# Kernel optimization log

Hardware: AMD Instinct MI355X
Metric: run time of the kernel (lower is better)

The kernel has to match this reference:

```python
import jax
import jax.numpy as jnp
from jax import lax

D_MODEL = 2048
BATCH = 2
SEQ = 4096
DEPTH = 2

N_MIXERS = 2
ATT_HEADS = 16
ATT_HEAD_DIM = D_MODEL // ATT_HEADS
DILATED_PATTERNS = ((128, 1), (512, 4), (2048, 16))
ATT_BLOCK = 128
LSTM_HEADS = 4
LSTM_V_DIM = D_MODEL // LSTM_HEADS
LSTM_QK_DIM = LSTM_V_DIM // 2
LSTM_QK_WIDTH = LSTM_HEADS * LSTM_QK_DIM
LSTM_IN_WIDTH = 2 * LSTM_QK_WIDTH + 2 * D_MODEL + 2 * LSTM_HEADS
LSTM_CHUNK = 64
LSTM_CONV = 4
FFN_DIM = ((8 * D_MODEL // 3 + 255) // 256) * 256
FFN_CONV = 3
NORM_EPS = 1e-6


def rms_norm(x, g):
    xf = x.astype(jnp.float32)
    y = xf * lax.rsqrt(jnp.mean(xf * xf, axis=-1, keepdims=True) + NORM_EPS)
    return y * g.astype(jnp.float32)


def causal_dwconv(x, w, b):
    K = w.shape[0]
    S = x.shape[1]
    xp = jnp.pad(x, ((0, 0), (K - 1, 0), (0, 0)))
    y = b
    for j in range(K):
        y = y + w[j] * xp[:, j:j + S]
    return y


def dilated_branch(q, k, v, window, dil):
    B, H, S, hd = q.shape
    n_sub = -(-S // dil)
    nb = -(-n_sub // ATT_BLOCK)
    lp = nb * ATT_BLOCK
    pad = lp * dil - S

    def to_blocks(t):
        t = jnp.pad(t, ((0, 0), (0, 0), (0, pad), (0, 0)))
        t = t.reshape(B, H, lp, dil, hd).transpose(0, 1, 3, 2, 4)
        return t.reshape(B, H, dil, nb, ATT_BLOCK, hd)

    def with_prev(t):
        prev = jnp.pad(t[:, :, :, :-1], ((0, 0), (0, 0), (0, 0), (1, 0), (0, 0), (0, 0)))
        return jnp.concatenate([prev, t], axis=4)

    qb = to_blocks(q)
    kb = with_prev(to_blocks(k))
    vb = with_prev(to_blocks(v))
    s = jnp.einsum('bhrnid,bhrnjd->bhrnij', qb, kb)
    i = jnp.arange(ATT_BLOCK)[:, None]
    j = jnp.arange(2 * ATT_BLOCK)[None, :]
    dist = ATT_BLOCK + i - j
    band = (dist >= 0) & (dist <= window // dil)
    has_prev = (jnp.arange(nb) > 0)[:, None, None] | (j >= ATT_BLOCK)[None]
    valid = band[None] & has_prev
    s = jnp.where(valid, s, -jnp.inf)
    mx = jnp.max(s, axis=-1, keepdims=True)
    p = jnp.exp(s - mx)
    den = jnp.sum(p, axis=-1)
    o = jnp.einsum('bhrnij,bhrnjd->bhrnid', p, vb) / den[..., None]
    lse = mx[..., 0] + jnp.log(den)
    o = o.reshape(B, H, dil, lp, hd).transpose(0, 1, 3, 2, 4).reshape(B, H, lp * dil, hd)[:, :, :S]
    lse = lse.reshape(B, H, dil, lp).transpose(0, 1, 3, 2).reshape(B, H, lp * dil)[:, :, :S]
    return o, lse


def dilated_attention(x, norm_g, w_qkv, q_gain, k_gain, w_o):
    B, S, _ = x.shape
    h = rms_norm(x, norm_g).astype(x.dtype)
    z = (h @ w_qkv).reshape(B, S, 3, ATT_HEADS, ATT_HEAD_DIM)
    z = z.astype(jnp.float32).transpose(2, 0, 3, 1, 4)
    q = rms_norm(z[0], q_gain) * (ATT_HEAD_DIM ** -0.5)
    k = rms_norm(z[1], k_gain)
    v = z[2]
    outs = []
    lses = []
    for window, dil in DILATED_PATTERNS:
        o, l = dilated_branch(q, k, v, window, dil)
        outs.append(o)
        lses.append(l)
    wts = jax.nn.softmax(jnp.stack(lses), axis=0)
    o = jnp.einsum('gbhs,gbhsd->bshd', wts, jnp.stack(outs)).reshape(B, S, D_MODEL)
    return o.astype(x.dtype) @ w_o


def mlstm_mixer(x, norm_g, w_in, gate_bias, conv_w, conv_b, head_gain, w_out):
    B, S, _ = x.shape
    H, dk, dv, L = LSTM_HEADS, LSTM_QK_DIM, LSTM_V_DIM, LSTM_CHUNK
    QKW = LSTM_QK_WIDTH
    h = rms_norm(x, norm_g).astype(x.dtype)
    z = h @ w_in
    qk = jax.nn.silu(causal_dwconv(z[..., :2 * QKW], conv_w, conv_b)).astype(jnp.float32)
    q = qk[..., :QKW].reshape(B, S, H, dk).transpose(0, 2, 1, 3)
    k = qk[..., QKW:].reshape(B, S, H, dk).transpose(0, 2, 1, 3) * (dk ** -0.5)
    v = z[..., 2 * QKW:2 * QKW + D_MODEL].astype(jnp.float32).reshape(B, S, H, dv).transpose(0, 2, 1, 3)
    o_gate = jax.nn.sigmoid(z[..., 2 * QKW + D_MODEL:2 * QKW + 2 * D_MODEL].astype(jnp.float32))
    gates = (z[..., 2 * QKW + 2 * D_MODEL:].astype(jnp.float32) + gate_bias.astype(jnp.float32)).transpose(0, 2, 1)
    log_i = gates[:, :H]
    log_f = jax.nn.log_sigmoid(gates[:, H:])
    nc = S // L

    def chunks(t):
        return jnp.moveaxis(t.reshape((B, H, nc, L) + t.shape[3:]), 2, 0)

    causal = jnp.tril(jnp.ones((L, L), dtype=bool))

    def step(carry, inp):
        C, n, m = carry
        qc, kc, vc, lic, lfc = inp
        b = jnp.cumsum(lfc, axis=-1)
        D = jnp.where(causal, b[..., :, None] - b[..., None, :] + lic[..., None, :], -jnp.inf)
        g = b + m[..., None]
        m_t = jnp.maximum(g, jnp.max(D, axis=-1))
        P = jnp.exp(D - m_t[..., None])
        inter = jnp.exp(g - m_t)
        W = P * jnp.einsum('bhld,bhsd->bhls', qc, kc)
        num = inter[..., None] * jnp.einsum('bhld,bhde->bhle', qc, C) + jnp.einsum('bhls,bhse->bhle', W, vc)
        den = inter * jnp.einsum('bhld,bhd->bhl', qc, n) + jnp.sum(W, axis=-1)
        h_c = num / jnp.maximum(jnp.abs(den), jnp.exp(-m_t))[..., None]
        bL = b[..., -1]
        a = bL[..., None] - b + lic
        m_new = jnp.maximum(bL + m, jnp.max(a, axis=-1))
        decay = jnp.exp(bL + m - m_new)
        wts = jnp.exp(a - m_new[..., None])
        C_new = decay[..., None, None] * C + jnp.einsum('bhs,bhsd,bhse->bhde', wts, kc, vc)
        n_new = decay[..., None] * n + jnp.einsum('bhs,bhsd->bhd', wts, kc)
        return (C_new, n_new, m_new), h_c

    init = (jnp.zeros((B, H, dk, dv), jnp.float32), jnp.zeros((B, H, dk), jnp.float32), jnp.zeros((B, H), jnp.float32))
    _, hs = lax.scan(step, init, (chunks(q), chunks(k), chunks(v), chunks(log_i), chunks(log_f)))
    hs = jnp.moveaxis(hs, 0, 2).reshape(B, H, S, dv).transpose(0, 2, 1, 3)
    hs = rms_norm(hs, head_gain.reshape(H, dv)).reshape(B, S, D_MODEL) * o_gate
    return hs.astype(x.dtype) @ w_out


def conv_ffn(x, norm_g, w_up, conv_w, conv_b, w_down):
    h = rms_norm(x, norm_g).astype(x.dtype)
    u = causal_dwconv(h @ w_up, conv_w, conv_b)
    gate = u[..., :FFN_DIM]
    up = u[..., FFN_DIM:]
    return (jax.nn.silu(gate) * up) @ w_down


def setup_inputs(seed: int = 0) -> dict:
    key = jax.random.key(seed)
    ks = jax.random.split(key, 24)
    n_a = (DEPTH + 1) // 2
    n_b = DEPTH // 2
    res = (2 * DEPTH) ** -0.5
    f32 = jnp.float32

    def nrm(k, shape, scale):
        return scale * jax.random.normal(k, shape, f32)

    def gain(k, shape):
        return 1.0 + nrm(k, shape, 0.05)

    def conv_init(k, n, width, ch):
        ident = jnp.zeros((width, ch), f32).at[width - 1].set(1.0)
        return ident[None] + nrm(k, (n, width, ch), 0.3)

    x = jax.random.normal(ks[0], (BATCH, SEQ, D_MODEL), f32)
    lstm_gate_bias = jnp.concatenate([
        nrm(ks[8], (n_b, LSTM_HEADS), 0.1),
        jnp.linspace(3.0, 6.0, LSTM_HEADS, dtype=f32)[None] + nrm(ks[9], (n_b, LSTM_HEADS), 0.1)], axis=1)
    return {
        'x': x,
        'attn_norm': gain(ks[1], (n_a, D_MODEL)),
        'attn_w_qkv': nrm(ks[2], (n_a, D_MODEL, 3 * D_MODEL), D_MODEL ** -0.5),
        'attn_q_gain': gain(ks[3], (n_a, ATT_HEAD_DIM)),
        'attn_k_gain': gain(ks[4], (n_a, ATT_HEAD_DIM)),
        'attn_w_o': nrm(ks[5], (n_a, D_MODEL, D_MODEL), res * D_MODEL ** -0.5),
        'lstm_norm': gain(ks[6], (n_b, D_MODEL)),
        'lstm_w_in': nrm(ks[7], (n_b, D_MODEL, LSTM_IN_WIDTH), D_MODEL ** -0.5),
        'lstm_gate_bias': lstm_gate_bias,
        'lstm_conv_w': conv_init(ks[10], n_b, LSTM_CONV, 2 * LSTM_QK_WIDTH),
        'lstm_conv_b': nrm(ks[11], (n_b, 2 * LSTM_QK_WIDTH), 0.01),
        'lstm_head_gain': gain(ks[12], (n_b, D_MODEL)),
        'lstm_w_out': nrm(ks[13], (n_b, D_MODEL, D_MODEL), res * D_MODEL ** -0.5),
        'ffn_norm': gain(ks[14], (DEPTH, D_MODEL)),
        'ffn_w_up': nrm(ks[15], (DEPTH, D_MODEL, 2 * FFN_DIM), D_MODEL ** -0.5),
        'ffn_conv_w': conv_init(ks[16], DEPTH, FFN_CONV, 2 * FFN_DIM),
        'ffn_conv_b': nrm(ks[17], (DEPTH, 2 * FFN_DIM), 0.01),
        'ffn_w_down': nrm(ks[18], (DEPTH, FFN_DIM, D_MODEL), res * FFN_DIM ** -0.5),
    }


def reference(x, attn_norm, attn_w_qkv, attn_q_gain, attn_k_gain, attn_w_o,
              lstm_norm, lstm_w_in, lstm_gate_bias, lstm_conv_w, lstm_conv_b, lstm_head_gain, lstm_w_out,
              ffn_norm, ffn_w_up, ffn_conv_w, ffn_conv_b, ffn_w_down):
    for i in range(DEPTH):
        j = i // N_MIXERS
        if i % N_MIXERS == 0:
            x = x + dilated_attention(x, attn_norm[j], attn_w_qkv[j], attn_q_gain[j], attn_k_gain[j], attn_w_o[j])
        else:
            x = x + mlstm_mixer(x, lstm_norm[j], lstm_w_in[j], lstm_gate_bias[j], lstm_conv_w[j],
                                lstm_conv_b[j], lstm_head_gain[j], lstm_w_out[j])
        x = x + conv_ffn(x, ffn_norm[i], ffn_w_up[i], ffn_conv_w[i], ffn_conv_b[i], ffn_w_down[i])
    return x
```

## Files before the change

### kernel.hip

```cpp
#include <hip/hip_runtime.h>
#include <cstdio>
#include <cstdint>
#include <cstring>

namespace pg8 {
#define PG8_LAS __attribute__((address_space(3)))
typedef unsigned short bf16_t;
typedef short bf16x8 __attribute__((ext_vector_type(8)));
typedef float f32x4 __attribute__((ext_vector_type(4)));
typedef unsigned u32x4 __attribute__((ext_vector_type(4)));
constexpr int BM = 256, BK = 64, HALF = 128, HTB = HALF * BK * 2  , STAGE_BYTES = 8 * HTB, NXCD = 8, WGM = 8;

__host__ __device__ __forceinline__ int lds_byte(int r, int c) { const int st = (r >> 4) * 2 + (c >> 5), rr = r & 15, cc = c & 31, ob = rr * 64 + cc * 2; return st * 1024 + (ob ^ (((ob >> 9) & 1) << 5)); }
__host__ __device__ __forceinline__ void stage_rc(int b, int& R, int& C) { const int st = b / 1024, sb = b % 1024, swz = sb ^ (((sb >> 9) & 1) << 5); R = (st >> 1) * 16 + swz / 64; C = (st & 1) * 32 + (swz % 64) / 2; }
__host__ __device__ __forceinline__ int perm32(int rho) { const int n = rho >> 4, i = rho & 15; return 8 * (i >> 2) + 4 * n + (i & 3); }

struct Unit { int pm, pn; };
struct Gemm { const bf16_t* A; const bf16_t* Bt; int M, N, K; };

struct StaticOrder {
    int nM, nN, nwg, G, c;
    __host__ __device__ void init(int M, int N, int G_, int c_) { nM = M / BM; nN = N / BM; nwg = nM * nN; G = G_; c = c_; }
    __host__ __device__ void init_tiles(int nM_, int nN_, int G_, int c_) { nM = nM_; nN = nN_; nwg = nM * nN; G = G_; c = c_; }
    __host__ __device__ bool next(int i, Unit& u) const {
// ... 129 lines not shown
                    for (int n = 0; n < 2; ++n) *(PG8_LAS f32x4*)(tails + (((wid * 2 + ai) * 2 + (fr - 14)) * 2 + bj) * 32 + fq * 8 + n * 4) = acc[ai][bj][3][n];
        }
        const PG8_LAS float* rsl = tails + 2048 + 256 * ui;
        PG8_LAS float* coef = tails + 2048 + 12 * 256;
        { const int tid_ = threadIdx.x; if (tid_ < 256) { const int a_ = tid_ >> 5, c_ = tid_ & 31;
            const float* src = (a_ < 6 ? cw + (a_ >> 1) * 2 * FF : cb) + (a_ & 1) * FF + 128 * u.pn + 4 * c_;
            *(PG8_LAS f32x4*)(coef + a_ * 128 + 4 * c_) = *(const f32x4*)src; } }
        asm volatile("s_waitcnt lgkmcnt(0)" ::: "memory"); __builtin_amdgcn_s_barrier(); asm volatile("" ::: "memory");
        const bool is15 = (fr == 15), ge14 = (fr >= 14);
#pragma unroll
        for (int ai = 0; ai < 2; ++ai) {
            const bool has_src = !(ai == 0 && wr == 0);
            const int swid = (wr ^ 1) * 4 + wc, sai = (wr == 1) ? ai : ai - 1;
#pragma unroll
            for (int n = 0; n < 2; ++n) {
                f32x4 gv[4];
#pragma unroll
                for (int bj = 0; bj < 2; ++bj) {
                    const PG8_LAS float* cfp = coef + bj * 128 + 32 * wc + 8 * fq + 4 * n;
                    const f32x4 w0 = *(const PG8_LAS f32x4*)cfp, w1 = *(const PG8_LAS f32x4*)(cfp + 256), w2 = *(const PG8_LAS f32x4*)(cfp + 512), bb = *(const PG8_LAS f32x4*)(cfp + 768);
                    f32x4 prev = (f32x4){0.f, 0.f, 0.f, 0.f};
                    if (ge14 && has_src) { prev = *(const PG8_LAS f32x4*)(tails + (((swid * 2 + sai) * 2 + (fr - 14)) * 2 + bj) * 32 + fq * 8 + n * 4);
                        if (ssq) prev = prev * rsl[128 * ai + 64 * wr - 16 + fr]; }
#pragma unroll
                    for (int m = 0; m < 4; ++m) {
                        f32x4 cur = acc[ai][bj][m][n]; if (ssq) cur = cur * rsl[128 * ai + 64 * wr + 16 * m + fr];
                        const int t = tbase + 128 * ai + 64 * wr + 16 * m + fr;
                        f32x4 cv;
#pragma unroll
                        for (int e = 0; e < 4; ++e) {
                            float p1 = dpp_ror1(is15 ? prev[e] : cur[e]), p2 = dpp_ror2(ge14 ? prev[e] : cur[e]);
                            if (ai == 0 && m == 0) { p1 = (t >= 1) ? p1 : 0.f; p2 = (t >= 2) ? p2 : 0.f; }
                            cv[e] = bb[e] + w0[e] * p2 + w1[e] * p1 + w2[e] * cur[e]; }
                        if (bj == 0) {
#pragma unroll
                            for (int e = 0; e < 4; ++e) gv[m][e] = cv[e] * __builtin_amdgcn_rcpf(1.f + __expf(-cv[e]));
                        } else { const f32x4 o = gv[m] * cv; const int rl = 128 * ai + 64 * wr + 16 * m + fr;
                            if (rl >= 2 && rl < 2 + TSTRIDE && t < SEQL) { typedef unsigned u32x2 __attribute__((ext_vector_type(2))); u32x2 w; w.x = cvt_pk_bf16(o[0], o[1]); w.y = cvt_pk_bf16(o[2], o[3]);
                                *(u32x2*)(G + (size_t)(seq * SEQL + t) * FF + ch0 + 4 * n) = w; } }
                        prev = cur;
                    }
                }
            }
        }
    }
};
struct EpiConvGateT {
    static constexpr bool PERM = true, AFTER_DRAIN = false, ACC_INIT = false;
    static constexpr int TPS = 17, TSTRIDE = 241, SEQL = 4096, FF = 5632;
    static __host__ __device__ __forceinline__ int a_row0(int pm) { return pm * BM; }
    static __host__ __device__ __forceinline__ int b_row0(int pn) { return (pn / TPS) * SEQL + (pn % TPS) * TSTRIDE - 2; }
    bf16_t* G; const float* cw; const float* cb; PG8_LAS float* xl;
    __device__ __forceinline__ void operator()(f32x4 (&acc)[2][2][4][2], const Unit& u, int wr, int wc, int fr, int fq, int ui) const {
        const int wid = wr * 4 + wc, lane = fq * 16 + fr, seq = u.pn / TPS, tbase = (u.pn % TPS) * TSTRIDE - 2;
        PG8_LAS unsigned* tails = (PG8_LAS unsigned*)xl; PG8_LAS unsigned short* ob = (PG8_LAS unsigned short*)(xl + 2048) + wid * 512; PG8_LAS float* coef = xl + 4096; const PG8_LAS float* rsl = xl + 5120 + 256 * ui;
#pragma unroll
        for (int bj = 0; bj < 2; ++bj) { const f32x4 r0 = *(const PG8_LAS f32x4*)(rsl + 128 * bj + 32 * wc + 8 * fq), r1 = *(const PG8_LAS f32x4*)(rsl + 128 * bj + 32 * wc + 8 * fq + 4);
#pragma unroll
            for (int ai = 0; ai < 2; ++ai)
#pragma unroll
                for (int m = 0; m < 4; ++m) { acc[ai][bj][m][0] = acc[ai][bj][m][0] * r0; acc[ai][bj][m][1] = acc[ai][bj][m][1] * r1; } }
        if (fq == 3) {
#pragma unroll
            for (int bj = 0; bj < 2; ++bj)
#pragma unroll
                for (int ai = 0; ai < 2; ++ai)
#pragma unroll
                    for (int m = 0; m < 4; ++m) tails[((wid * 2 + bj) * 8 + ai * 4 + m) * 16 + fr] = cvt_pk_bf16(acc[ai][bj][m][1][2], acc[ai][bj][m][1][3]);
        }
        { const int tid_ = threadIdx.x; if (tid_ < 256) { const int a_ = tid_ >> 5, c_ = tid_ & 31, up_ = a_ >> 2, j_ = a_ & 3;
            const float* src = (j_ < 3 ? cw + j_ * 2 * FF : cb) + up_ * FF + 128 * u.pm + 4 * c_;
            *(PG8_LAS f32x4*)(coef + a_ * 128 + 4 * c_) = *(const f32x4*)src; } }
        asm volatile("s_waitcnt lgkmcnt(0)" ::: "memory"); __builtin_amdgcn_s_barrier(); asm volatile("" ::: "memory");
#pragma unroll
        for (int bj = 0; bj < 2; ++bj) {
            const bool has_src = (wc > 0) || (bj == 1);
            const int swid = (wc > 0) ? wid - 1 : wr * 4 + 3, sbj = (wc > 0) ? bj : 0;
            const bool firstgrp = (tbase < 0) && (bj == 0) && (wc == 0) && (fq == 0);
#pragma unroll
            for (int mp = 0; mp < 2; ++mp) {
                unsigned pk[2][2][2];
#pragma unroll
                for (int mq = 0; mq < 2; ++mq) { const int m = 2 * mp + mq;
                    f32x2 cv[2][4];
#pragma unroll
                    for (int ai = 0; ai < 2; ++ai) {
                        f32x2 P[5];
#pragma unroll
                        for (int k = 0; k < 4; ++k) P[k + 1] = (f32x2){acc[ai][bj][m][k >> 1][2 * (k & 1)], acc[ai][bj][m][k >> 1][2 * (k & 1) + 1]};
                        float p6 = __shfl_up(P[4].x, 16), p7 = __shfl_up(P[4].y, 16);
                        if (fq == 0) { unsigned tv = 0u; if (has_src) tv = tails[((swid * 2 + sbj) * 8 + ai * 4 + m) * 16 + fr];
                            p6 = __builtin_bit_cast(float, tv << 16); p7 = __builtin_bit_cast(float, tv & 0xffff0000u); }
                        if (firstgrp) P[1] = (f32x2){0.f, 0.f};
                        P[0] = (f32x2){p6, p7};
                        const PG8_LAS float* cf = coef + ai * 512 + 64 * wr + 16 * m + fr; const float w0 = cf[0], w1 = cf[128], w2 = cf[256], bb = cf[384];
                        const f32x2 W0 = {w0, w0}, W1 = {w1, w1}, W2 = {w2, w2}, BB = {bb, bb};
#pragma unroll
                        for (int k = 0; k < 4; ++k) { const f32x2 Q = {P[k].y, P[k + 1].x};
                            cv[ai][k] = W2 * P[k + 1] + (W1 * Q + (W0 * P[k] + BB)); }
                    }
                    float o[8];
#pragma unroll
                    for (int k = 0; k < 4; ++k) { const f32x2 t = cv[0][k] * (f32x2){-1.4426950408889634f, -1.4426950408889634f};
                        const f32x2 d = (f32x2){__builtin_amdgcn_exp2f(t.x), __builtin_amdgcn_exp2f(t.y)} + (f32x2){1.f, 1.f};
                        const f32x2 r = {__builtin_amdgcn_rcpf(d.x), __builtin_amdgcn_rcpf(d.y)};
                        const f32x2 ov = cv[0][k] * r * cv[1][k]; o[2 * k] = ov.x; o[2 * k + 1] = ov.y; }
#pragma unroll
                    for (int n = 0; n < 2; ++n) { pk[mq][n][0] = cvt_pk_bf16(o[4 * n], o[4 * n + 1]); pk[mq][n][1] = cvt_pk_bf16(o[4 * n + 2], o[4 * n + 3]); }
                }
#pragma unroll
                for (int n = 0; n < 2; ++n) {
#pragma unroll
                    for (int mq = 0; mq < 2; ++mq) {
                        ob[(4 * fq + 0) * 32 + 16 * mq + fr] = (unsigned short)(pk[mq][n][0] & 0xffffu); ob[(4 * fq + 1) * 32 + 16 * mq + fr] = (unsigned short)(pk[mq][n][0] >> 16);
                        ob[(4 * fq + 2) * 32 + 16 * mq + fr] = (unsigned short)(pk[mq][n][1] & 0xffffu); ob[(4 * fq + 3) * 32 + 16 * mq + fr] = (unsigned short)(pk[mq][n][1] >> 16); }
                    asm volatile("s_waitcnt lgkmcnt(0)" ::: "memory");
                    { const int trow = lane >> 2, chunk = lane & 3; const u32x4 v = *(const PG8_LAS u32x4*)(ob + trow * 32 + chunk * 8);
                      const int tl = 128 * bj + 32 * wc + 8 * (trow >> 2) + 4 * n + (trow & 3), t = tbase + tl;
                      asm volatile("s_waitcnt lgkmcnt(0)" ::: "memory");
                      if (tl >= 2 && tl < 2 + TSTRIDE && t < SEQL) *(u32x4*)(G + (size_t)(seq * SEQL + t) * FF + 128 * u.pm + 64 * wr + 32 * mp + 8 * chunk) = v; }
                }
            }
        }
    }
};
template <class Epi, class Sched, bool ALIGN_EPI = false, bool SP2 = false>
__device__ __forceinline__ void gemm_phase(PG8_LAS unsigned char* lds, const Gemm g, const Sched& S, const Epi& E) {
    const int tid = threadIdx.x, wid = __builtin_amdgcn_readfirstlane(tid >> 6), lane = tid & 63, wr = wid >> 2, wc = wid & 3, fr = lane & 15, fq = lane >> 4;
    const int K = g.K, nt = K / BK;
    unsigned voffA[2], voffB[2];
#pragma unroll
    for (int i = 0; i < 2; ++i) { int R, C; stage_rc(tid * 16 + i * 8192, R, C); const int Rb = Epi::PERM ? ((R & ~31) + perm32(R & 31)) : R;
        voffA[i] = (unsigned)(R * K + C) * 2u; voffB[i] = (unsigned)(Rb * K + C) * 2u; }
    const size_t kstep = (size_t)(BK * 2);
    const size_t hstep = (size_t)HALF * K * 2;
    const size_t tstep = 2 * hstep;
    const unsigned ldsw = (unsigned)wid * 1024u;
    const int aoff = lds_byte(wr * 64 + fr, fq * 8), boff = lds_byte(wc * 32 + fr, fq * 8);
#define PG8_SA(b, h) (((b) * 2 + (h)) * HTB)
#define PG8_SB(b, h) ((4 + (b) * 2 + (h)) * HTB)
#define PG8_STAGE(bufoff, gbase, voff) do { _Pragma("unroll") for (int _i = 0; _i < 2; ++_i) \
        __builtin_amdgcn_global_load_lds((const unsigned*)((const char*)(gbase) + (voff)[_i]), (PG8_LAS unsigned*)(lds + (bufoff) + ldsw + _i * 8192), 16, 0, 0); } while (0)
#define PG8_LDA(dst, b, h) do { _Pragma("unroll") for (int m = 0; m < 4; ++m) _Pragma("unroll") for (int k = 0; k < 2; ++k) dst[m][k] = *(const PG8_LAS bf16x8*)(lds + PG8_SA(b, h) + aoff + m * 2048 + k * 1024); } while (0)
#define PG8_LDB(dst, b, h) do { _Pragma("unroll") for (int n = 0; n < 2; ++n) _Pragma("unroll") for (int k = 0; k < 2; ++k) dst[n][k] = *(const PG8_LAS bf16x8*)(lds + PG8_SB(b, h) + boff + n * 2048 + k * 1024); } while (0)
#define PG8_MMA(ai, bj, At, Bt) do { __builtin_amdgcn_s_setprio(1); _Pragma("unroll") for (int m = 0; m < 4; ++m) _Pragma("unroll") for (int n = 0; n < 2; ++n) _Pragma("unroll") for (int k = 0; k < 2; ++k) \
        acc[ai][bj][m][n] = __builtin_amdgcn_mfma_f32_16x16x32_bf16(Bt[n][k], At[m][k], acc[ai][bj][m][n], 0, 0, 0); __builtin_amdgcn_s_setprio(0); } while (0)
#define PG8_WAIT_V(n) asm volatile("s_waitcnt vmcnt(" #n ")" ::: "memory")
#define PG8_WAIT_L(n) asm volatile("s_waitcnt lgkmcnt(" #n ")" ::: "memory")
#define PG8_BAR __builtin_amdgcn_s_barrier()
#define PG8_SCHED __builtin_amdgcn_sched_barrier(0)
    Unit cur, nxt; int ui = 0;
    if (!S.next(0, cur)) return;
    f32x4 acc[2][2][4][2];
    if constexpr (Epi::ACC_INIT) E.init(acc, cur, wr, wc, fr, fq); else {
#pragma unroll
    for (int a = 0; a < 2; ++a)
#pragma unroll
        for (int b = 0; b < 2; ++b)
#pragma unroll
            for (int m = 0; m < 4; ++m)
#pragma unroll
                for (int n = 0; n < 2; ++n) acc[a][b][m][n] = (f32x4){0.f, 0.f, 0.f, 0.f}; }
    bf16x8 At[4][2], B0[2][2], B1[2][2];
    const char* cA = (const char*)g.A + (long)Epi::a_row0(cur.pm) * (long)(K * 2); const char* cB = (const char*)g.Bt + (long)Epi::b_row0(cur.pn) * (long)(K * 2);
    S.a_ready(cur);
    if constexpr (SP2) {
        PG8_STAGE(PG8_SB(0, 0), cB, voffB); PG8_STAGE(PG8_SB(0, 1), cB + hstep, voffB); PG8_STAGE(PG8_SA(0, 0), cA, voffA); PG8_STAGE(PG8_SA(0, 1), cA + hstep, voffA);
        if (wr == 1) PG8_BAR;
        PG8_WAIT_V(2); PG8_BAR;
        PG8_STAGE(PG8_SB(1, 0), cB + kstep, voffB); PG8_STAGE(PG8_SA(1, 0), cA + kstep, voffA); PG8_STAGE(PG8_SB(1, 1), cB + hstep + kstep, voffB);
        PG8_WAIT_V(6); PG8_BAR;
    } else {
        PG8_STAGE(PG8_SB(0, 0), cB, voffB); PG8_STAGE(PG8_SA(0, 0), cA, voffA); PG8_STAGE(PG8_SB(0, 1), cB + hstep, voffB); PG8_STAGE(PG8_SA(0, 1), cA + hstep, voffA);
        if (wr == 1) PG8_BAR;
        PG8_WAIT_V(4); PG8_BAR;
        PG8_STAGE(PG8_SB(1, 0), cB + kstep, voffB); PG8_STAGE(PG8_SA(1, 0), cA + kstep, voffA); PG8_STAGE(PG8_SB(1, 1), cB + hstep + kstep, voffB);
        PG8_WAIT_V(6); PG8_BAR;
    }
    for (;;) {
        const bool has_next = S.next(ui + 1, nxt);
        const char* nA = has_next ? (const char*)g.A + (long)Epi::a_row0(nxt.pm) * (long)(K * 2) : cA; const char* nB = has_next ? (const char*)g.Bt + (long)Epi::b_row0(nxt.pn) * (long)(K * 2) : cB;
        for (int t = 0; t < nt; t += 2) {
            const bool last = (t == nt - 2);
            const char* a1 = cA + (size_t)(t + 1) * kstep;
            const char* a2 = last ? nA : cA + (size_t)(t + 2) * kstep; const char* b2 = last ? nB : cB + (size_t)(t + 2) * kstep;
            const char* a3 = a2 + kstep; const char* b3 = b2 + kstep;
            if (last && has_next) S.a_ready(nxt);
            if constexpr (SP2) {
            PG8_LDB(B0, 0, 0); PG8_LDB(B1, 0, 1); PG8_SCHED; PG8_LDA(At, 0, 0); PG8_STAGE(PG8_SA(1, 1), a1 + hstep, voffA);
// ... 218 lines not shown

__device__ __forceinline__ void p_convert(const Frame& F, const float* W, bf16* WT, int K, int ldn, int N, bool gate_perm = false, int rank0 = 0, int nranks = 0, const float* kgain = nullptr) {
    LAS float* scr = (LAS float*)(F.lds + F.wave * 16384);
    if (nranks == 0) nranks = F.G;
    if (F.vcu < rank0 || F.vcu >= rank0 + nranks) return;
    const int gw = (F.vcu - rank0) * NWAVES + F.wave, NGW = nranks * NWAVES;
    const int nblk = N / 32, items = (K / 64) * nblk;
    const LAS float* kgl = nullptr;
    if (kgain) { LAS float* gl = (LAS float*)(F.lds + NWAVES * 16384); __syncthreads();
        for (int i = F.tid; i < K / 4; i += NTHREADS) *(LAS f32x4*)(gl + 4 * i) = *(const f32x4*)(kgain + 4 * i);
        __syncthreads(); kgl = gl; }
    f32x4 cur[8], nxt[8];
    if (gw < items) transpose_load(W, ldn, nblk, gw, F.lane, nxt);
    for (int it = gw; it < items; it += NGW) {
#pragma unroll
        for (int i = 0; i < 8; ++i) cur[i] = nxt[i];
        if (it + NGW < items) transpose_load(W, ldn, nblk, it + NGW, F.lane, nxt);
        transpose_store(cur, K, nblk, WT, scr, it, F.lane, gate_perm, kgl);
    }
}

__device__ __forceinline__ void p_pack_gates(const Frame& F, const float* w_in, float* gwt) {
    for (int id = F.vcu * NTHREADS + F.tid; id < DM * 2; id += F.G * NTHREADS) { const int k = id >> 1, hf = id & 1; *(f32x4*)(gwt + k * 8 + hf * 4) = *(const f32x4*)(w_in + (size_t)k * INW + INW_MAIN + hf * 4); }
}
template <bool XBF> __device__ __forceinline__ int nrm_idx(int q, int lane) { return XBF ? 2 * (64 * (q >> 1) + lane) + (q & 1) : 64 * q + lane; }
template <bool XBF> __device__ __forceinline__ f32x4 nrm_ld(const void* x, size_t row, int q, int lane) {
    if constexpr (XBF) { const v2u w = ((const v2u*)((const bf16*)x + row * DM))[nrm_idx<XBF>(q, lane)]; return (f32x4){bflo(w.x), bfhi(w.x), bflo(w.y), bfhi(w.y)}; }
    else return ((const f32x4*)((const float*)x + row * DM))[nrm_idx<XBF>(q, lane)];
}
template <bool XBF> __device__ __forceinline__ void p_rmsnorm(const Frame& F, const void* x, const float* g, bf16* hn, const float* w_in, const float* gate_bias, float* gates) {
    const int gw = F.vcu * NWAVES + F.wave, NGW = F.G * NWAVES, lane = F.lane;
    LAS float* gwl = (LAS float*)F.lds;
    if (w_in) { __syncthreads();
#pragma unroll
        for (int i = 0; i < 8; ++i) { const int id = F.tid + NTHREADS * i, k = id >> 1; *(LAS f32x4*)(gwl + (k >> 3) * 68 + (k & 7) * 8 + (id & 1) * 4) = *(const f32x4*)(w_in + id * 4); }
        __syncthreads(); }
    f32x4 gg[8], nx[8];
#pragma unroll
    for (int j = 0; j < 8; ++j) gg[j] = ((const f32x4*)g)[nrm_idx<XBF>(j, lane)];
    if (gw < MROWS) {
#pragma unroll
        for (int j = 0; j < 8; ++j) nx[j] = nrm_ld<XBF>(x, (size_t)gw, j, lane); }
    for (int row = gw; row < MROWS; row += NGW) {
        f32x4 v[8]; float s = 0.f;
#pragma unroll
        for (int j = 0; j < 8; ++j) { v[j] = nx[j]; s += (v[j].x * v[j].x + v[j].y * v[j].y) + (v[j].z * v[j].z + v[j].w * v[j].w); }
        if (row + NGW < MROWS) {
#pragma unroll
            for (int j = 0; j < 8; ++j) nx[j] = nrm_ld<XBF>(x, (size_t)(row + NGW), j, lane); }
        const float rstd = 1.f / sqrtf(wave_sum(s) * (1.f / DM) + NORM_EPS);
#pragma unroll
        for (int j = 0; j < 8; ++j) v[j] = v[j] * rstd * gg[j];
        if constexpr (XBF) { v4u* o16 = (v4u*)(hn + (size_t)row * DM) + lane;
#pragma unroll
            for (int jj = 0; jj < 4; ++jj) { v4u w; w.x = pk2(v[2 * jj].x, v[2 * jj].y); w.y = pk2(v[2 * jj].z, v[2 * jj].w); w.z = pk2(v[2 * jj + 1].x, v[2 * jj + 1].y); w.w = pk2(v[2 * jj + 1].z, v[2 * jj + 1].w); o16[64 * jj] = w; } }
        else {
            const bool odd = lane & 1; bf16* ob_ = hn + (size_t)row * DM;
#pragma unroll
            for (int jj = 0; jj < 4; ++jj) { const unsigned a0 = pk2(v[2 * jj].x, v[2 * jj].y), a1 = pk2(v[2 * jj].z, v[2 * jj].w), b0 = pk2(v[2 * jj + 1].x, v[2 * jj + 1].y), b1 = pk2(v[2 * jj + 1].z, v[2 * jj + 1].w);
                const unsigned s0 = odd ? a0 : b0, s1 = odd ? a1 : b1;
                const unsigned r0 = (unsigned)__builtin_amdgcn_mov_dpp((int)s0, 0xB1, 0xf, 0xf, true), r1 = (unsigned)__builtin_amdgcn_mov_dpp((int)s1, 0xB1, 0xf, 0xf, true);
                v4u w; if (odd) { w.x = r0; w.y = r1; w.z = b0; w.w = b1; } else { w.x = a0; w.y = a1; w.z = r0; w.w = r1; }
                *(v4u*)(ob_ + 4 * (64 * (2 * jj + (odd ? 1 : 0)) + (lane & ~1))) = w; } }
        if (w_in) {
            float acc[8];
#pragma unroll
            for (int q = 0; q < 8; ++q) acc[q] = 0.f;
#pragma unroll
            for (int j = 0; j < 8; ++j) { asm volatile("" ::: "memory");
#pragma unroll
                for (int e = 0; e < 4; ++e) { const int k = 4 * nrm_idx<XBF>(j, lane) + e; const LAS float* wp = gwl + (k >> 3) * 68 + (k & 7) * 8; const f32x4 a = *(const LAS f32x4*)wp, b = *(const LAS f32x4*)(wp + 4); const float hv = v[j][e];
                    acc[0] += hv * a.x; acc[1] += hv * a.y; acc[2] += hv * a.z; acc[3] += hv * a.w; acc[4] += hv * b.x; acc[5] += hv * b.y; acc[6] += hv * b.z; acc[7] += hv * b.w; } }
#pragma unroll
            for (int q = 0; q < 8; ++q) acc[q] = wave_sum(acc[q]);
            if (lane < 8) { float r = acc[0];
#pragma unroll
                for (int q = 1; q < 8; ++q) r = (lane == q) ? acc[q] : r;
                gates[(size_t)row * 8 + lane] = r + gate_bias[lane]; }
        }
    }
}

__device__ __forceinline__ void unpack8(const v4u v, float (&f)[8]) { f[0] = bflo(v.x); f[1] = bfhi(v.x); f[2] = bflo(v.y); f[3] = bfhi(v.y); f[4] = bflo(v.z); f[5] = bfhi(v.z); f[6] = bflo(v.w); f[7] = bfhi(v.w); }
__device__ __forceinline__ void p_lstm_conv(const Frame& F, const bf16* z, const float* cw, const float* cb, bf16* qk) {
    constexpr int NCH = DM / 8, SEGR = 16, NSEG = MROWS / SEGR;
    const int total = NCH * NSEG, stride = F.G * NTHREADS;
    for (int item = F.vcu * NTHREADS + F.tid; item < total; item += stride) {
        const int cc = item % NCH, seg = item / NCH, c = 8 * cc, r0 = seg * SEGR, t0 = r0 & (SEQ - 1);
        float w[4][8], bb[8];
        { const f32x4 b0 = *(const f32x4*)(cb + c), b1 = *(const f32x4*)(cb + c + 4);
#pragma unroll
          for (int e = 0; e < 4; ++e) { bb[e] = b0[e]; bb[4 + e] = b1[e]; }
#pragma unroll
          for (int j = 0; j < 4; ++j) { const f32x4 w0 = *(const f32x4*)(cw + j * DM + c), w1 = *(const f32x4*)(cw + j * DM + c + 4);
#pragma unroll
              for (int e = 0; e < 4; ++e) { w[j][e] = w0[e]; w[j][4 + e] = w1[e]; } } }
        const float sc = (c >= QKW) ? 0.0625f : 1.f;
        float x3[8], x2[8], x1[8];
#pragma unroll
        for (int e = 0; e < 8; ++e) { x3[e] = 0.f; x2[e] = 0.f; x1[e] = 0.f; }
        if (t0 > 0) { unpack8(*(const v4u*)(z + (size_t)(r0 - 3) * INW_MAIN + c), x3); unpack8(*(const v4u*)(z + (size_t)(r0 - 2) * INW_MAIN + c), x2); unpack8(*(const v4u*)(z + (size_t)(r0 - 1) * INW_MAIN + c), x1); }
#pragma unroll 4
        for (int r = 0; r < SEGR; ++r) {
            float x0[8]; unpack8(*(const v4u*)(z + (size_t)(r0 + r) * INW_MAIN + c), x0);
            float o[8];
#pragma unroll
            for (int e = 0; e < 8; ++e) { const float a = bb[e] + w[0][e] * x3[e] + w[1][e] * x2[e] + w[2][e] * x1[e] + w[3][e] * x0[e]; o[e] = siluf_(a) * sc; x3[e] = x2[e]; x2[e] = x1[e]; x1[e] = x0[e]; }
            v4u ow; ow.x = pk2(o[0], o[1]); ow.y = pk2(o[2], o[3]); ow.z = pk2(o[4], o[5]); ow.w = pk2(o[6], o[7]);
            *(v4u*)(qk + (size_t)(r0 + r) * DM + c) = ow;
        }
    }
}

typedef short bf16x8 __attribute__((ext_vector_type(8)));
typedef short s16x4 __attribute__((ext_vector_type(4)));
typedef float f32x16 __attribute__((ext_vector_type(16)));
typedef __attribute__((address_space(3))) const unsigned char* lds_cptr;
__device__ __forceinline__ s16x4 vtr(lds_cptr p) { return __builtin_bit_cast(s16x4, __builtin_amdgcn_ds_read_tr16_b64_v4i16((__attribute__((address_space(3))) s16x4*)p)); }
__device__ __forceinline__ bf16x8 cat8(s16x4 lo, s16x4 hi) { return (bf16x8){lo[0], lo[1], lo[2], lo[3], hi[0], hi[1], hi[2], hi[3]}; }

constexpr int NSL = 17;
constexpr size_t CST_SLICE = 16384;
constexpr int L2_KSTR = 576, L2_KBUF = 64 * L2_KSTR;
constexpr int L2_VBUF = 64 * 64;

__device__ __forceinline__ float log_sigmoidf_(float x) { return (x >= 0.f) ? -log1pf(__expf(-x)) : x - log1pf(__expf(x)); }
__device__ __forceinline__ void p_lstm_scan2(const Frame& F, const float* gates, float* U, float* Mx, float* E) {
    if (F.vcu >= 8) return;
    const int bh = F.vcu, b = bh >> 2, h = bh & 3, tid = F.tid, lane = F.lane, w = F.wave, t0 = tid * 8;
    LAS float* wsum = (LAS float*)F.lds; LAS float* wmax = wsum + 8;
    const float* gb = gates + (size_t)(b * SEQ + t0) * 8;
    float lf[8], li[8];
#pragma unroll
    for (int i = 0; i < 8; ++i) { lf[i] = gb[i * 8 + 4 + h]; li[i] = gb[i * 8 + h]; }
    float s = 0.f;
#pragma unroll
    for (int i = 0; i < 8; ++i) { lf[i] = log_sigmoidf_(lf[i]); s += lf[i]; }
    float inc = s;
#pragma unroll
    for (int o = 1; o < 64; o <<= 1) { const float y = __shfl_up(inc, o); if (lane >= o) inc += y; }
    __syncthreads();
    if (lane == 63) wsum[w] = inc;
    __syncthreads();
    float base = 0.f;
#pragma unroll
    for (int q = 0; q < 8; ++q) base += (q < w) ? wsum[q] : 0.f;
    float Fc = base + inc - s, lm = -INFINITY; float u[8], Fv[8];
#pragma unroll
    for (int i = 0; i < 8; ++i) { Fc += lf[i]; Fv[i] = Fc; u[i] = li[i] - Fc; lm = fmaxf(lm, u[i]); }
    float pm = lm;
#pragma unroll
    for (int o = 1; o < 64; o <<= 1) { const float y = __shfl_up(pm, o); if (lane >= o) pm = fmaxf(pm, y); }
    if (lane == 63) wmax[w] = pm;
    __syncthreads();
    float mm = __shfl_up(pm, 1); if (lane == 0) mm = 0.f;
#pragma unroll
    for (int q = 0; q < 8; ++q) mm = fmaxf(mm, (q < w) ? wmax[q] : 0.f);
    mm = fmaxf(mm, 0.f);
#pragma unroll
    for (int i = 0; i < 8; ++i) { mm = fmaxf(mm, u[i]); U[bh * SEQ + t0 + i] = u[i]; Mx[bh * SEQ + t0 + i] = mm; E[bh * SEQ + t0 + i] = __expf(-(Fv[i] + mm)); }
    __syncthreads();
}

__device__ __forceinline__ void p_lstm_state(const Frame& F, const bf16* qk, const bf16* z, const float* U, const float* Mx, unsigned char* cst, float* nst) {
    const int item = F.vcu; if (item >= 8 * NSL) return;
    const int bh = item / NSL, j = item % NSL, b = bh >> 2, h = bh & 3;
// ... 302 lines not shown
        *(v4u*)(O + (size_t)row * DM + c8 * 8) = o;
    }
}

__device__ __forceinline__ void p_gemm_bf16(const Frame& F, const bf16* A, const bf16* Bt, int N, int K, bf16* O) {
    pg8::Gemm g{A, Bt, MROWS, N, K}; pg8::EpiBf16<0> E{O, N, nullptr, 0, 0, 1.f};
    pg8::StaticOrder S; S.init(MROWS, N, F.G, (int)blockIdx.x);
    pg8::gemm_phase<pg8::EpiBf16<0>, pg8::StaticOrder, true, true>(F.lds, g, S, E);
}
template <bool RB_IN, bool RB_OUT, bool WITH_SSQ> __device__ __forceinline__ void p_gemm_res(const Frame& F, const bf16* A, const bf16* Bt, int N, int K, const void* base, void* out, float* ssq = nullptr) {
    pg8::Gemm g{A, Bt, MROWS, N, K}; pg8::EpiRes<RB_IN, RB_OUT, WITH_SSQ> E{base, out, N, ssq};
    pg8::StaticOrder S; S.init(MROWS, N, F.G, (int)blockIdx.x);
    pg8::gemm_phase<pg8::EpiRes<RB_IN, RB_OUT, WITH_SSQ>, pg8::StaticOrder, true, true>(F.lds, g, S, E);
}
__device__ __forceinline__ void p_gemm_convgate(const Frame& F, const bf16* X, const bf16* Wt, const float* cw, const float* cb, bf16* Gout, const float* ssq) {
    pg8::Gemm g{Wt, X, FFN2, MROWS, DM}; pg8::EpiConvGateT E{Gout, cw, cb, (PG8_LAS float*)(F.lds + RING_BYTES)};
    pg8::StaticOrder S; S.init_tiles(FFN2 / 256, 2 * pg8::EpiConvGateT::TPS, F.G, (int)blockIdx.x);
    { LAS float* rsl = (LAS float*)(F.lds + RING_BYTES) + 5120; const int rl = F.tid >> 1, hf = F.tid & 1;
      __syncthreads();
#pragma unroll 2
      for (int i = 0; i < 7; ++i) { pg8::Unit u; if (!S.next(i, u)) break;
          int grow = pg8::EpiConvGateT::b_row0(u.pn) + rl; grow = grow < 0 ? 0 : (grow > MROWS - 1 ? MROWS - 1 : grow);
          const float* sp = ssq + (size_t)grow * 32 + 16 * hf; const f32x4 a0 = *(const f32x4*)sp, a1 = *(const f32x4*)(sp + 4), a2 = *(const f32x4*)(sp + 8), a3 = *(const f32x4*)(sp + 12);
          float t = ((a0[0] + a0[1]) + (a0[2] + a0[3])) + ((a1[0] + a1[1]) + (a1[2] + a1[3])) + ((a2[0] + a2[1]) + (a2[2] + a2[3])) + ((a3[0] + a3[1]) + (a3[2] + a3[3]));
          t += __shfl_xor(t, 1); if (hf == 0) rsl[256 * i + rl] = __builtin_amdgcn_rsqf(t * (1.f / DM) + NORM_EPS); }
      __syncthreads(); }
    pg8::gemm_phase<pg8::EpiConvGateT, pg8::StaticOrder, true, true>(F.lds, g, S, E);
}

__device__ __forceinline__ void p_gemm_qkv(const Frame& F, const bf16* A, const bf16* Bt, const float* qg, const float* kg, bf16* O) {
    pg8::Gemm g{A, Bt, MROWS, NQKV, DM}; pg8::EpiQKV E{O, NQKV, qg, kg, (PG8_LAS float*)(F.lds + RING_BYTES), 0.08838834764831845f * 1.4426950408889634f};
    pg8::StaticOrder S; S.init(MROWS, NQKV, F.G, (int)blockIdx.x);
    pg8::gemm_phase<pg8::EpiQKV, pg8::StaticOrder, true, true>(F.lds, g, S, E);
}

constexpr int N_PHASES = 15;
__global__ void __launch_bounds__(NTHREADS, 2) mega(Args args) {
    extern __shared__ __attribute__((aligned(16))) unsigned char lds_raw[];
    Frame F; F.lds = (LAS unsigned char*)lds_raw;
    F.tid = threadIdx.x; F.lane = F.tid & 63; F.wave = __builtin_amdgcn_readfirstlane(F.tid >> 6);
    F.G = gridDim.x; { const int bx = blockIdx.x; F.vcu = (F.G % 8 == 0) ? (bx % 8) * (F.G / 8) + bx / 8 : bx; }
    volatile LAS unsigned* MISC = (volatile LAS unsigned*)(F.lds + MISC_OFF);
    static_assert(L3_END <= MISC_OFF, "LDS map");
    for (int u = F.tid; u < (LDS_BYTES - MISC_OFF) / 4; u += NTHREADS) ((LAS unsigned*)(F.lds + MISC_OFF))[u] = 0u;
    __syncthreads();
    unsigned char* ws = args.ws;
    unsigned* ctl = (unsigned*)(ws + WS_CTL);
    XcdBarrier bar = xcd_barrier_post(ctl + CW_BAR, MISC);

    const float* x = args.in[0];
    const float *attn_norm = args.in[1], *w_qkv = args.in[2], *q_gain = args.in[3], *k_gain = args.in[4], *w_o = args.in[5];
    const float *lstm_norm = args.in[6], *w_in = args.in[7], *gate_bias = args.in[8], *lconv_w = args.in[9], *lconv_b = args.in[10], *head_gain = args.in[11], *w_out = args.in[12];
    const float *ffn_norm = args.in[13], *w_up = args.in[14], *fconv_w = args.in[15], *fconv_b = args.in[16], *w_down = args.in[17];
    float* out = args.out;
    bf16 *Wqkv = (bf16*)(ws + WS_WQKV), *Wo = (bf16*)(ws + WS_WO), *Win = (bf16*)(ws + WS_WIN), *Wout = (bf16*)(ws + WS_WOUT), *Wup = (bf16*)(ws + WS_WUP), *Wdn = (bf16*)(ws + WS_WDN);
    bf16 *HN = (bf16*)(ws + WS_HN), *G = (bf16*)(ws + WS_G), *QKV = (bf16*)(ws + WS_QKV), *O = (bf16*)(ws + WS_O), *QKC = (bf16*)(ws + WS_QKC), *U = (bf16*)(ws + WS_U);
    bf16* OG = (bf16*)(ws + WS_QKC); float* LSE = (float*)(ws + WS_G);
    float* SSQ = (float*)(ws + WS_SSQ); float* GWT = (float*)(ws + WS_GWT); bf16* XR = (bf16*)(ws + WS_XR);
    float *GATES = (float*)(ws + WS_GATES), *SU = (float*)(ws + WS_SU), *SM = (float*)(ws + WS_SM), *SE = (float*)(ws + WS_SE);

    const int lo = args.ph_lo, hi = args.ph_hi;
#define IN(k) (lo <= (k) && (k) < hi)

    int ph = 0;
#ifndef PROBE_MASK
#define PROBE_MASK 0u
#endif
#define PHASE(body) do { if (IN(ph)) { body; if ((PROBE_MASK >> ph) & 1u) { body; } } if (IN(ph) && IN(ph + 1)) xcd_barrier(bar); ++ph; } while (0)
    PHASE(
        p_convert(F, w_qkv, Wqkv, DM, NQKV, NQKV);
        p_convert(F, w_o, Wo, DM, DM, DM);
        p_convert(F, w_in, Win, DM, INW, INW_MAIN);
        p_convert(F, w_out, Wout, DM, DM, DM);
        p_convert(F, w_up, Wup, DM, FFN2, FFN2, true, 0, 0, ffn_norm);
        p_convert(F, w_down, Wdn, FFN, DM, DM);
        p_pack_gates(F, w_in, GWT);
        p_rmsnorm<false>(F, x, attn_norm, HN, nullptr, nullptr, nullptr));
    PHASE(p_gemm_qkv(F, HN, Wqkv, q_gain, k_gain, QKV));
    PHASE(p_attn(F, QKV, q_gain, k_gain, OG, LSE));
    PHASE(p_attn_combine(F, OG, LSE, O));
    PHASE((p_gemm_res<false, true, true>(F, O, Wo, DM, DM, x, XR, SSQ)));
    PHASE(p_gemm_convgate(F, XR, Wup, fconv_w, fconv_b, G, SSQ));
    PHASE((p_gemm_res<true, true, false>(F, G, Wdn, DM, FFN, XR, XR)));
    PHASE(p_rmsnorm<true>(F, XR, lstm_norm, HN, GWT, gate_bias, GATES));
    PHASE(p_gemm_bf16(F, HN, Win, INW_MAIN, DM, QKV));
    PHASE(p_lstm_scan2(F, GATES, SU, SM, SE); p_lstm_conv(F, QKV, lconv_w, lconv_b, QKC));
    PHASE(p_lstm_state(F, QKC, QKV, SU, SM, ws + WS_CST, (float*)(ws + WS_NST));
          p_convert(F, w_up + (size_t)DM * FFN2, Wup + (size_t)FFN2 * DM, DM, FFN2, FFN2, true, 8 * NSL, F.G - 8 * NSL, ffn_norm + DM);
          p_convert(F, w_down + (size_t)FFN * DM, Wdn + (size_t)DM * FFN, FFN, DM, DM, false, 8 * NSL, F.G - 8 * NSL));
    PHASE(p_lstm_out(F, QKC, QKV, SU, SM, SE, ws + WS_CST, (const float*)(ws + WS_NST), head_gain, O));
    PHASE((p_gemm_res<true, true, true>(F, O, Wout, DM, DM, XR, XR, SSQ)));
    PHASE(p_gemm_convgate(F, XR, Wup + (size_t)FFN2 * DM, fconv_w + 3 * FFN2, fconv_b + FFN2, G, SSQ));
    PHASE((p_gemm_res<true, false, false>(F, G, Wdn + (size_t)DM * FFN, DM, FFN, XR, out)));
#undef PHASE
#undef IN
}

extern "C" void kernel_launch(void* const* d_in, const int* in_sizes, int n_in, void* d_out, int out_size, void* d_ws, size_t ws_size, hipStream_t stream) {
    static int grid = 0;
    if (grid == 0) {
        if (n_in != 18 || in_sizes[0] != MROWS * DM || out_size != MROWS * DM || ws_size < WS_END) { fprintf(stderr, "kernel_launch: unexpected problem (n_in %d, ws %zu < %zu)\n", n_in, ws_size, (size_t)WS_END); grid = -1; return; }
        int dev = 0, cus = 0, per_cu = 0;
        if (hipGetDevice(&dev) != hipSuccess || hipDeviceGetAttribute(&cus, hipDeviceAttributeMultiprocessorCount, dev) != hipSuccess) { grid = -1; return; }
        if (hipFuncSetAttribute((const void*)mega, hipFuncAttributeMaxDynamicSharedMemorySize, LDS_BYTES) != hipSuccess) { fprintf(stderr, "kernel_launch: hipFuncSetAttribute failed\n"); grid = -1; return; }
        if (hipOccupancyMaxActiveBlocksPerMultiprocessor(&per_cu, (const void*)mega, NTHREADS, LDS_BYTES) != hipSuccess || per_cu < 1) { fprintf(stderr, "kernel_launch: occupancy query says %d\n", per_cu); per_cu = 1; }
        (void)hipGetLastError();
        grid = cus;
    }
    if (grid < 0) return;
    if (hipMemsetAsync((char*)d_ws + WS_CTL, 0, CTL_ZERO_BYTES, stream) != hipSuccess) return;
    Args a; memset(&a, 0, sizeof(a));
    for (int i = 0; i < 18; ++i) a.in[i] = (const float*)d_in[i];
    a.out = (float*)d_out; a.ws = (unsigned char*)d_ws; a.ph_lo = 0; a.ph_hi = N_PHASES;
    void* kargs[] = {&a};
    hipError_t e = hipLaunchCooperativeKernel((const void*)mega, dim3(grid), dim3(NTHREADS), kargs, LDS_BYTES, stream);
    if (e != hipSuccess) { fprintf(stderr, "kernel_launch: cooperative launch failed: %s; plain launch instead\n", hipGetErrorString(e)); (void)hipGetLastError();
        hipLaunchKernelGGL(mega, dim3(grid), dim3(NTHREADS), LDS_BYTES, stream, a); }
}
```

Measured before the change: 1.831 ms.

## Add multi-row LSTM norm with fused gate projection and scalarize conv-gate epilogue

Replaces the generic rmsnorm-plus-gate phase before the mLSTM with a dedicated routine. Each wave now processes four rows at once, so every LDS gate-weight load is reused across those rows, and the cross-lane reductions are combined using permlane swaps and DPP row sums. It also prefetches the next input chunk while computing the current one. Separately, the FFN conv-gate epilogue moves from packed f32x2 arithmetic to scalar float math using __expf, which may change instruction selection in that hot epilogue.

```diff
diff --git a/kernel.hip b/kernel.hip
--- a/kernel.hip
+++ b/kernel.hip
@@ -235,29 +235,25 @@
                 unsigned pk[2][2][2];
 #pragma unroll
                 for (int mq = 0; mq < 2; ++mq) { const int m = 2 * mp + mq;
-                    f32x2 cv[2][4];
+                    float cv[2][8];
 #pragma unroll
                     for (int ai = 0; ai < 2; ++ai) {
-                        f32x2 P[5];
-#pragma unroll
-                        for (int k = 0; k < 4; ++k) P[k + 1] = (f32x2){acc[ai][bj][m][k >> 1][2 * (k & 1)], acc[ai][bj][m][k >> 1][2 * (k & 1) + 1]};
-                        float p6 = __shfl_up(P[4].x, 16), p7 = __shfl_up(P[4].y, 16);
+                        float sq[8];
+#pragma unroll
+                        for (int j = 0; j < 8; ++j) sq[j] = acc[ai][bj][m][j >> 2][j & 3];
+                        float p6 = __shfl_up(sq[6], 16), p7 = __shfl_up(sq[7], 16);
                         if (fq == 0) { unsigned tv = 0u; if (has_src) tv = tails[((swid * 2 + sbj) * 8 + ai * 4 + m) * 16 + fr];
                             p6 = __builtin_bit_cast(float, tv << 16); p7 = __builtin_bit_cast(float, tv & 0xffff0000u); }
-                        if (firstgrp) P[1] = (f32x2){0.f, 0.f};
-                        P[0] = (f32x2){p6, p7};
+                        if (firstgrp) { sq[0] = 0.f; sq[1] = 0.f; }
                         const PG8_LAS float* cf = coef + ai * 512 + 64 * wr + 16 * m + fr; const float w0 = cf[0], w1 = cf[128], w2 = cf[256], bb = cf[384];
-                        const f32x2 W0 = {w0, w0}, W1 = {w1, w1}, W2 = {w2, w2}, BB = {bb, bb};
-#pragma unroll
-                        for (int k = 0; k < 4; ++k) { const f32x2 Q = {P[k].y, P[k + 1].x};
-                            cv[ai][k] = W2 * P[k + 1] + (W1 * Q + (W0 * P[k] + BB)); }
+                        cv[ai][0] = bb + w0 * p6 + w1 * p7 + w2 * sq[0];
+                        cv[ai][1] = bb + w0 * p7 + w1 * sq[0] + w2 * sq[1];
+#pragma unroll
+                        for (int j = 2; j < 8; ++j) cv[ai][j] = bb + w0 * sq[j - 2] + w1 * sq[j - 1] + w2 * sq[j];
                     }
                     float o[8];
 #pragma unroll
-                    for (int k = 0; k < 4; ++k) { const f32x2 t = cv[0][k] * (f32x2){-1.4426950408889634f, -1.4426950408889634f};
-                        const f32x2 d = (f32x2){__builtin_amdgcn_exp2f(t.x), __builtin_amdgcn_exp2f(t.y)} + (f32x2){1.f, 1.f};
-                        const f32x2 r = {__builtin_amdgcn_rcpf(d.x), __builtin_amdgcn_rcpf(d.y)};
-                        const f32x2 ov = cv[0][k] * r * cv[1][k]; o[2 * k] = ov.x; o[2 * k + 1] = ov.y; }
+                    for (int j = 0; j < 8; ++j) o[j] = cv[0][j] * __builtin_amdgcn_rcpf(1.f + __expf(-cv[0][j])) * cv[1][j];
 #pragma unroll
                     for (int n = 0; n < 2; ++n) { pk[mq][n][0] = cvt_pk_bf16(o[4 * n], o[4 * n + 1]); pk[mq][n][1] = cvt_pk_bf16(o[4 * n + 2], o[4 * n + 3]); }
                 }
@@ -642,6 +638,75 @@
 }
 
 __device__ __forceinline__ void unpack8(const v4u v, float (&f)[8]) { f[0] = bflo(v.x); f[1] = bfhi(v.x); f[2] = bflo(v.y); f[3] = bfhi(v.y); f[4] = bflo(v.z); f[5] = bfhi(v.z); f[6] = bflo(v.w); f[7] = bfhi(v.w); }
+__device__ __forceinline__ float swapadd32(float a, float b) { asm volatile("s_nop 1\n\tv_permlane32_swap_b32 %0, %1" : "+v"(a), "+v"(b)); return a + b; }
+__device__ __forceinline__ float swapadd16(float a, float b) { asm volatile("s_nop 1\n\tv_permlane16_swap_b32 %0, %1" : "+v"(a), "+v"(b)); return a + b; }
+__device__ __forceinline__ float wave_sum_dpp(float v) { v = row16_sum(v);
+    const int u = __builtin_bit_cast(int, v);
+    return (__builtin_bit_cast(float, __builtin_amdgcn_readlane(u, 0)) + __builtin_bit_cast(float, __builtin_amdgcn_readlane(u, 16))) + (__builtin_bit_cast(float, __builtin_amdgcn_readlane(u, 32)) + __builtin_bit_cast(float, __builtin_amdgcn_readlane(u, 48))); }
+__device__ __forceinline__ void p_lstm_norm(const Frame& F, const bf16* x, const float* g, bf16* hn, const float* gwt, const float* gate_bias, float* gates) {
+    const int gw = __builtin_amdgcn_readfirstlane(F.vcu * NWAVES + F.wave), NGW = F.G * NWAVES, lane = F.lane;
+    LAS float* gwl = (LAS float*)F.lds;
+    __syncthreads();
+#pragma unroll
+    for (int i = 0; i < 8; ++i) { const int id = F.tid + NTHREADS * i, k = id >> 1; *(LAS f32x4*)(gwl + (k >> 3) * 68 + (k & 7) * 8 + (id & 1) * 4) = *(const f32x4*)(gwt + id * 4); }
+    __syncthreads();
+    const float gb = gate_bias[lane & 7];
+    for (int row0 = gw; row0 < MROWS; row0 += 4 * NGW) {
+        v4u raw[4][4];
+#pragma unroll
+        for (int r = 0; r < 4; ++r) { const int row = min(row0 + r * NGW, MROWS - 1);
+#pragma unroll
+            for (int jj = 0; jj < 4; ++jj) raw[r][jj] = ((const v4u*)(x + (size_t)row * DM))[64 * jj + lane]; }
+        float rstd[4];
+#pragma unroll
+        for (int r = 0; r < 4; ++r) { float s = 0.f;
+#pragma unroll
+            for (int jj = 0; jj < 4; ++jj) { const v4u w = raw[r][jj];
+                s += (bflo(w.x) * bflo(w.x) + bfhi(w.x) * bfhi(w.x)) + (bflo(w.y) * bflo(w.y) + bfhi(w.y) * bfhi(w.y)) + (bflo(w.z) * bflo(w.z) + bfhi(w.z) * bfhi(w.z)) + (bflo(w.w) * bflo(w.w) + bfhi(w.w) * bfhi(w.w)); }
+            rstd[r] = 1.f / sqrtf(wave_sum_dpp(s) * (1.f / DM) + NORM_EPS); }
+        float acc[4][8];
+#pragma unroll
+        for (int r = 0; r < 4; ++r)
+#pragma unroll
+            for (int q = 0; q < 8; ++q) acc[r][q] = 0.f;
+        const bf16* xr[4]; bf16* hr[4]; bool ok[4];
+#pragma unroll
+        for (int r = 0; r < 4; ++r) { const int row = row0 + r * NGW; ok[r] = row < MROWS; const int rc = min(row, MROWS - 1); xr[r] = x + (size_t)rc * DM; hr[r] = hn + (size_t)rc * DM; }
+        v4u cur[4];
+#pragma unroll
+        for (int r = 0; r < 4; ++r) cur[r] = ((const v4u*)xr[r])[lane];
+#pragma unroll 1
+        for (int jj = 0; jj < 4; ++jj) {
+            v4u nxt[4]; const int jn = jj < 3 ? jj + 1 : 3;
+#pragma unroll
+            for (int r = 0; r < 4; ++r) nxt[r] = ((const v4u*)xr[r])[64 * jn + lane];
+            const f32x4 gg0 = ((const f32x4*)g)[2 * (64 * jj + lane)], gg1 = ((const f32x4*)g)[2 * (64 * jj + lane) + 1];
+            float v[4][8];
+#pragma unroll
+            for (int r = 0; r < 4; ++r) { const v4u w = cur[r]; const f32x4 g0 = gg0 * rstd[r], g1 = gg1 * rstd[r];
+                v[r][0] = bflo(w.x) * g0.x; v[r][1] = bfhi(w.x) * g0.y; v[r][2] = bflo(w.y) * g0.z; v[r][3] = bfhi(w.y) * g0.w;
+                v[r][4] = bflo(w.z) * g1.x; v[r][5] = bfhi(w.z) * g1.y; v[r][6] = bflo(w.w) * g1.z; v[r][7] = bfhi(w.w) * g1.w;
+                if (ok[r]) { v4u o; o.x = pk2(v[r][0], v[r][1]); o.y = pk2(v[r][2], v[r][3]); o.z = pk2(v[r][4], v[r][5]); o.w = pk2(v[r][6], v[r][7]); ((v4u*)hr[r])[64 * jj + lane] = o; } }
+            const LAS float* wp = gwl + (64 * jj + lane) * 68;
+#pragma unroll
+            for (int e = 0; e < 8; ++e) { const f32x4 a = *(const LAS f32x4*)(wp + e * 8), b = *(const LAS f32x4*)(wp + e * 8 + 4);
+#pragma unroll
+                for (int r = 0; r < 4; ++r) { const float hv = v[r][e]; acc[r][0] += hv * a.x; acc[r][1] += hv * a.y; acc[r][2] += hv * a.z; acc[r][3] += hv * a.w; acc[r][4] += hv * b.x; acc[r][5] += hv * b.y; acc[r][6] += hv * b.z; acc[r][7] += hv * b.w; } }
+#pragma unroll
+            for (int r = 0; r < 4; ++r) cur[r] = nxt[r];
+        }
+        float X[16], Z[8];
+#pragma unroll
+        for (int j = 0; j < 16; ++j) { const int r = j >> 3, q = j & 7; X[j] = swapadd32(acc[r][q], acc[r + 2][q]); }
+#pragma unroll
+        for (int i = 0; i < 8; ++i) Z[i] = row16_sum(swapadd16(X[i], X[i + 8]));
+        { const int rho = lane >> 4, l = lane & 15, row = row0 + rho * NGW; float rv = Z[0];
+#pragma unroll
+          for (int q = 1; q < 8; ++q) rv = (l == q) ? Z[q] : rv;
+          if (l < 8 && row < MROWS) gates[(size_t)row * 8 + l] = rv + gb; }
+    }
+}
+
 __device__ __forceinline__ void p_lstm_conv(const Frame& F, const bf16* z, const float* cw, const float* cb, bf16* qk) {
     constexpr int NCH = DM / 8, SEGR = 16, NSEG = MROWS / SEGR;
     const int total = NCH * NSEG, stride = F.G * NTHREADS;
@@ -1110,7 +1175,7 @@
     PHASE((p_gemm_res<false, true, true>(F, O, Wo, DM, DM, x, XR, SSQ)));
     PHASE(p_gemm_convgate(F, XR, Wup, fconv_w, fconv_b, G, SSQ));
     PHASE((p_gemm_res<true, true, false>(F, G, Wdn, DM, FFN, XR, XR)));
-    PHASE(p_rmsnorm<true>(F, XR, lstm_norm, HN, GWT, gate_bias, GATES));
+    PHASE(p_lstm_norm(F, XR, lstm_norm, HN, GWT, gate_bias, GATES));
     PHASE(p_gemm_bf16(F, HN, Win, INW_MAIN, DM, QKV));
     PHASE(p_lstm_scan2(F, GATES, SU, SM, SE); p_lstm_conv(F, QKV, lconv_w, lconv_b, QKC));
     PHASE(p_lstm_state(F, QKC, QKV, SU, SM, ws + WS_CST, (float*)(ws + WS_NST));
```

Result: no change. 1.828 ms (-0.1%).
